# Kernel optimization log

Hardware: AMD Instinct MI355X
Metric: run time of the kernel (lower is better)

Reference implementation:

```python
"""One inference step (DEPTH layers) of a hybrid streaming encoder: parallel stick-breaking attention and HGRN2 branches merged by per-channel sigmoid gates, wrapped in a macaron pair of half-step SwiGLU FFNs, with 16 Hymba-style meta tokens prepended to every new stream.

Inputs:
  x_prompt      (BATCH, SEQ, D_MODEL)       first SEQ frames of BATCH new streams
  x_sample      (DEC_BATCH, DEC_SEQ, D_MODEL) next frames of DEC_BATCH running streams
  cache_sb_k/v  (DEPTH, DEC_BATCH, N_META + PAST_LEN, SB_HEADS, SB_HEAD_DIM) stick-breaking K/V rows: 16 pinned meta rows followed by the newest PAST_LEN frames
  state_hgrn    (DEPTH, DEC_BATCH, HG_HEADS, HG_HEAD_DIM, HG_HEAD_DIM) HGRN2 recurrent state
  + weights (see setup_inputs)
Returns the tuple
  (y_prompt       (BATCH, SEQ, D_MODEL),
   y_sample       (DEC_BATCH, DEC_SEQ, D_MODEL),
   prompt_sb_k    (DEPTH, BATCH, N_META + SEQ, SB_HEADS, SB_HEAD_DIM)   meta rows then frame rows,
   prompt_sb_v    (DEPTH, BATCH, N_META + SEQ, SB_HEADS, SB_HEAD_DIM),
   prompt_hgrn    (DEPTH, BATCH, HG_HEADS, HG_HEAD_DIM, HG_HEAD_DIM)  final state,
   sample_sb_k    (DEPTH, DEC_BATCH, DEC_SEQ, SB_HEADS, SB_HEAD_DIM)   new rows,
   sample_sb_v    (DEPTH, DEC_BATCH, DEC_SEQ, SB_HEADS, SB_HEAD_DIM),
   sample_hgrn    (DEPTH, DEC_BATCH, HG_HEADS, HG_HEAD_DIM, HG_HEAD_DIM) updated state)
"""
import jax, jax.numpy as jnp
from jax import lax
import numpy as np

D_MODEL = 1024
BATCH = 4
SEQ = 4096
DEPTH = 1
DEC_BATCH = 8
DEC_SEQ = 32
PAST_LEN = 2048

CHUNK = 64
N_META = 16
Q_BLOCK = 128
SB_HEADS = 8
SB_HEAD_DIM = 64
SB_WIDTH = SB_HEADS * SB_HEAD_DIM
HG_HEADS = 4
HG_HEAD_DIM = 128
HG_WIDTH = HG_HEADS * HG_HEAD_DIM
D_FF = 2816
EPS = 1e-6
IN_SPLITS = [SB_WIDTH, SB_WIDTH, SB_WIDTH, HG_WIDTH, HG_WIDTH, HG_WIDTH, HG_WIDTH, D_MODEL, D_MODEL]
N_IN = sum(IN_SPLITS)


def rmsnorm(x, g):
    xf = x.astype(jnp.float32)
    y = xf * lax.rsqrt(jnp.mean(xf * xf, axis=-1, keepdims=True) + EPS)
    return (y * g.astype(jnp.float32)).astype(x.dtype)


def half_ffn(x, g, w_gate, w_up, w_down):
    h = rmsnorm(x, g)
    return x + 0.5 * ((jax.nn.silu(h @ w_gate) * (h @ w_up)) @ w_down)


def sb_block(q, k, v, q_idx, k_idx):
    z = jnp.einsum('bqhd,bkhd->bhqk', q.astype(jnp.float32), k.astype(jnp.float32)) * (SB_HEAD_DIM ** -0.5)
    strict = k_idx[None, :] < q_idx[:, None]
    log_stay = jnp.where(strict, jax.nn.log_sigmoid(-z), 0.0)
    after = lax.cumsum(log_stay, axis=3, reverse=True) - log_stay
    a = jnp.where(strict, jnp.exp(jax.nn.log_sigmoid(z) + after), 0.0)
    return jnp.einsum('bhqk,bkhd->bqhd', a, v.astype(jnp.float32))


def sb_prompt(q, k, v):
    B, L, H, D = q.shape
    Lp = -(-L // Q_BLOCK) * Q_BLOCK
    pad = ((0, 0), (0, Lp - L), (0, 0), (0, 0))
    qp, kp, vp = jnp.pad(q, pad), jnp.pad(k, pad), jnp.pad(v, pad)
    n = Lp // Q_BLOCK
    qb = jnp.moveaxis(qp.reshape(B, n, Q_BLOCK, H, D), 1, 0)
    starts = jnp.arange(n, dtype=jnp.int32) * Q_BLOCK
    k_idx = jnp.arange(Lp, dtype=jnp.int32)
    out = lax.map(lambda a: sb_block(a[0], kp, vp, a[1] + jnp.arange(Q_BLOCK, dtype=jnp.int32), k_idx), (qb, starts))
    return jnp.moveaxis(out, 0, 1).reshape(B, Lp, H, D)[:, :L]


def hgrn_chunk(S, q, k, iv, logf):
    T = q.shape[1]
    b = jnp.cumsum(logf, axis=1)
    causal = jnp.arange(T)[:, None] >= jnp.arange(T)[None, :]
    diff = b[:, :, None] - b[:, None, :]
    decay = jnp.exp(jnp.where(causal[None, :, :, None, None], diff, -jnp.inf))
    scores = jnp.einsum('bthk,bshk,btshk->bhts', q, k, decay)
    o = jnp.einsum('bhts,bshv->bthv', scores, iv) + jnp.einsum('bthk,bhkv->bthv', q * jnp.exp(b), S)
    b_last = b[:, -1]
    S_new = jnp.exp(b_last)[..., None] * S + jnp.einsum('bshk,bshv->bhkv', k * jnp.exp(b_last[:, None] - b), iv)
    return o, S_new


def hgrn_prompt(q, k, iv, logf):
    B, L, H, K = q.shape
    V = iv.shape[-1]
    S0 = jnp.zeros((B, H, K, V), jnp.float32)
    o_meta, S = hgrn_chunk(S0, q[:, :N_META], k[:, :N_META], iv[:, :N_META], logf[:, :N_META])
    n = (L - N_META) // CHUNK
    blk = lambda a: jnp.moveaxis(a[:, N_META:].reshape(B, n, CHUNK, H, a.shape[-1]), 1, 0)

    def step(S, xs):
        o, S2 = hgrn_chunk(S, *xs)
        return S2, o

    S, outs = lax.scan(step, S, (blk(q), blk(k), blk(iv), blk(logf)))
    o_rest = jnp.moveaxis(outs, 0, 1).reshape(B, n * CHUNK, H, V)
    return jnp.concatenate([o_meta, o_rest], axis=1), S


def hgrn_lower_bounds(logits):
    p = jax.nn.softmax(logits.astype(jnp.float32), axis=0)
    return jnp.cumsum(p, axis=0) - p[0]


def setup_inputs(seed: int = 0) -> dict:
    key = jax.random.key(seed)
    ks = jax.random.split(key, 32)
    nrm = lambda k, s, sc: jax.random.normal(k, s, jnp.float32) * sc
    gain = lambda k, s: 1.0 + 0.02 * jax.random.normal(k, s, jnp.float32)
    L_cache = N_META + PAST_LEN
    return {
        'x_prompt': nrm(ks[0], (BATCH, SEQ, D_MODEL), 1.0),
        'x_sample': nrm(ks[1], (DEC_BATCH, DEC_SEQ, D_MODEL), 1.0),
        'cache_sb_k': nrm(ks[2], (DEPTH, DEC_BATCH, L_cache, SB_HEADS, SB_HEAD_DIM), 1.0),
        'cache_sb_v': nrm(ks[3], (DEPTH, DEC_BATCH, L_cache, SB_HEADS, SB_HEAD_DIM), 1.0),
        'state_hgrn': nrm(ks[4], (DEPTH, DEC_BATCH, HG_HEADS, HG_HEAD_DIM, HG_HEAD_DIM), 0.5),
        'meta_tokens': nrm(ks[5], (N_META, D_MODEL), 1.0),
        'ffn1_norm': gain(ks[6], (DEPTH, D_MODEL)),
        'ffn1_w_gate': nrm(ks[7], (DEPTH, D_MODEL, D_FF), D_MODEL ** -0.5),
        'ffn1_w_up': nrm(ks[8], (DEPTH, D_MODEL, D_FF), D_MODEL ** -0.5),
        'ffn1_w_down': nrm(ks[9], (DEPTH, D_FF, D_MODEL), D_FF ** -0.5),
        'mix_norm': gain(ks[10], (DEPTH, D_MODEL)),
        'w_in': nrm(ks[11], (DEPTH, D_MODEL, N_IN), D_MODEL ** -0.5),
        'b_gate': nrm(ks[12], (DEPTH, 2 * D_MODEL), 0.02),
        'hg_lb_logits': nrm(ks[13], (DEPTH + 1, HG_WIDTH), 0.1),
        'hg_out_norm': gain(ks[14], (DEPTH, HG_WIDTH)),
        'w_branch_a': nrm(ks[15], (DEPTH, SB_WIDTH, D_MODEL), SB_WIDTH ** -0.5),
        'w_branch_b': nrm(ks[16], (DEPTH, HG_WIDTH, D_MODEL), HG_WIDTH ** -0.5),
        'w_out': nrm(ks[17], (DEPTH, D_MODEL, D_MODEL), D_MODEL ** -0.5),
        'ffn2_norm': gain(ks[18], (DEPTH, D_MODEL)),
        'ffn2_w_gate': nrm(ks[19], (DEPTH, D_MODEL, D_FF), D_MODEL ** -0.5),
        'ffn2_w_up': nrm(ks[20], (DEPTH, D_MODEL, D_FF), D_MODEL ** -0.5),
        'ffn2_w_down': nrm(ks[21], (DEPTH, D_FF, D_MODEL), D_FF ** -0.5),
        'final_norm': gain(ks[22], (D_MODEL,)),
    }


def reference(x_prompt, x_sample, cache_sb_k, cache_sb_v, state_hgrn, meta_tokens,
              ffn1_norm, ffn1_w_gate, ffn1_w_up, ffn1_w_down, mix_norm, w_in, b_gate,
              hg_lb_logits, hg_out_norm, w_branch_a, w_branch_b, w_out,
              ffn2_norm, ffn2_w_gate, ffn2_w_up, ffn2_w_down, final_norm):
    lower = hgrn_lower_bounds(hg_lb_logits)
    split_at = np.cumsum(IN_SPLITS)[:-1].tolist()

    def pre_mix(x, l):
        x = half_ffn(x, ffn1_norm[l], ffn1_w_gate[l], ffn1_w_up[l], ffn1_w_down[l])
        h = rmsnorm(x, mix_norm[l])
        B, L, _ = h.shape
        qa, ka, va, zf, ih, qh, g, ga, gb = jnp.split(h @ w_in[l], split_at, axis=-1)
        heads_a = lambda a: a.reshape(B, L, SB_HEADS, SB_HEAD_DIM)
        heads_b = lambda a: a.astype(jnp.float32).reshape(B, L, HG_HEADS, HG_HEAD_DIM)
        lb = lower[l + 1]
        f = lb + (1.0 - lb) * jax.nn.sigmoid(zf.astype(jnp.float32))
        hg = (heads_b(qh), heads_b(1.0 - f), heads_b(ih), heads_b(jnp.log(f)))
        gates = jax.nn.sigmoid((jnp.concatenate([ga, gb], -1) + b_gate[l]).astype(jnp.float32))
        return x, (heads_a(qa), heads_a(ka), heads_a(va)), hg, g, gates

    def post_mix(x, l, oa, ob, g, gates):
        B, L, _ = x.shape
        on = ob * lax.rsqrt(jnp.mean(ob * ob, axis=-1, keepdims=True) + EPS) * hg_out_norm[l].astype(jnp.float32).reshape(HG_HEADS, HG_HEAD_DIM)
        ob = (on * jax.nn.silu(g.astype(jnp.float32).reshape(B, L, HG_HEADS, HG_HEAD_DIM))).reshape(B, L, HG_WIDTH).astype(x.dtype)
        oa = oa.reshape(B, L, SB_WIDTH).astype(x.dtype)
        gates = gates.astype(x.dtype)
        merged = gates[..., :D_MODEL] * (oa @ w_branch_a[l]) + gates[..., D_MODEL:] * (ob @ w_branch_b[l])
        x = x + merged @ w_out[l]
        return half_ffn(x, ffn2_norm[l], ffn2_w_gate[l], ffn2_w_up[l], ffn2_w_down[l])

    Bp = x_prompt.shape[0]
    xp = jnp.concatenate([jnp.broadcast_to(meta_tokens.astype(x_prompt.dtype)[None], (Bp, N_META, D_MODEL)), x_prompt], axis=1)
    pk, pv, ps = [], [], []
    for l in range(DEPTH):
        xp, (qa, ka, va), hg, g, gates = pre_mix(xp, l)
        oa = sb_prompt(qa, ka, va)
        ob, S = hgrn_prompt(*hg)
        xp = post_mix(xp, l, oa, ob, g, gates)
        pk.append(ka)
        pv.append(va)
        ps.append(S)
    y_prompt = rmsnorm(xp, final_norm)[:, N_META:]

    xs = x_sample
    T = xs.shape[1]
    Lc = cache_sb_k.shape[2]
    q_idx = Lc + jnp.arange(T, dtype=jnp.int32)
    k_idx = jnp.arange(Lc + T, dtype=jnp.int32)
    sk, sv, ss = [], [], []
    for l in range(DEPTH):
        xs, (qa, ka, va), hg, g, gates = pre_mix(xs, l)
        kk = jnp.concatenate([cache_sb_k[l], ka.astype(cache_sb_k.dtype)], axis=1)
        vv = jnp.concatenate([cache_sb_v[l], va.astype(cache_sb_v.dtype)], axis=1)
        oa = sb_block(qa, kk, vv, q_idx, k_idx)
        ob, S = hgrn_chunk(state_hgrn[l].astype(jnp.float32), *hg)
        xs = post_mix(xs, l, oa, ob, g, gates)
        sk.append(ka)
        sv.append(va)
        ss.append(S)
    y_sample = rmsnorm(xs, final_norm)

    return (y_prompt, y_sample, jnp.stack(pk), jnp.stack(pv), jnp.stack(ps), jnp.stack(sk), jnp.stack(sv), jnp.stack(ss))
```

## Files before the change

kernel.hip:

```cpp
#include <hip/hip_runtime.h>
#include <hip/hip_cooperative_groups.h>
#include <cstdio>
#include <cstdint>
namespace cg = cooperative_groups;
namespace pg8 {
#define PG8_LAS __attribute__((address_space(3)))
typedef unsigned short bf16_t;
typedef short bf16x8 __attribute__((ext_vector_type(8)));
typedef float f32x4 __attribute__((ext_vector_type(4)));
typedef unsigned u32x4 __attribute__((ext_vector_type(4)));
constexpr int BM = 256, BK = 64, HALF = 128, HTB = HALF * BK * 2  , STAGE_BYTES = 8 * HTB, NXCD = 8, WGM = 8;

__host__ __device__ __forceinline__ int lds_byte(int r, int c) { const int st = (r >> 4) * 2 + (c >> 5), rr = r & 15, cc = c & 31, ob = rr * 64 + cc * 2; return st * 1024 + (ob ^ (((ob >> 9) & 1) << 5)); }
__host__ __device__ __forceinline__ void stage_rc(int b, int& R, int& C) { const int st = b / 1024, sb = b % 1024, swz = sb ^ (((sb >> 9) & 1) << 5); R = (st >> 1) * 16 + swz / 64; C = (st & 1) * 32 + (swz % 64) / 2; }
__host__ __device__ __forceinline__ int perm32(int rho) { const int n = rho >> 4, i = rho & 15; return 8 * (i >> 2) + 4 * n + (i & 3); }

struct Unit { int pm, pn; };
struct Gemm { const bf16_t* A; const bf16_t* Bt; int M, N, K; };

struct StaticOrder {
    int nM, nN, nwg, G, c;
    __host__ __device__ void init(int M, int N, int G_, int c_) { nM = M / BM; nN = N / BM; nwg = nM * nN; G = G_; c = c_; }
    __host__ __device__ bool next(int i, Unit& u) const {
        const long L = (long)i * G + c; if (L >= nwg) return false;
// ... 119 lines not shown
#undef PG8_LDA
#undef PG8_LDB
#undef PG8_MMA
#undef PG8_WAIT_V
#undef PG8_WAIT_L
#undef PG8_BAR
#undef PG8_SCHED
}
}

#define LAS __attribute__((address_space(3)))
typedef unsigned short bf16;
typedef float f32x4 __attribute__((ext_vector_type(4)));
typedef float f32x16 __attribute__((ext_vector_type(16)));
typedef short bf16x8 __attribute__((ext_vector_type(8)));
typedef unsigned u32x4 __attribute__((ext_vector_type(4)));
typedef unsigned u32x2 __attribute__((ext_vector_type(2)));
typedef float f32x2 __attribute__((ext_vector_type(2)));
using pg8::cvt_pk_bf16;

constexpr int NWAVES = 8, NTHREADS = 512;
constexpr int D = 1024, FF = 2816, NIN = 5632;
constexpr int MP = 16384;
constexpr int MS = 256;
constexpr int MO = MP + MS;
constexpr int MX = MO + 16;
constexpr int MPAD = 16896;
constexpr int LP = 4112;
constexpr int LC = 2064;
constexpr float EPS = 1e-6f;
constexpr float LOG2E = 1.4426950408889634f;
constexpr float QSCALE = 0.125f * LOG2E;
constexpr float SB_EXIT = 152.0f;

constexpr size_t O_YP = 0, O_YS = 16777216, O_PK = 17039360, O_PV = 25460736, O_PH = 33882112, O_SK = 34144256, O_SV = 34275328, O_SH = 34406400;
constexpr size_t WS_WGU1 = 0, WS_WD1 = 11534336, WS_WIN = 17301504, WS_WA = 28835840, WS_WB = 29884416, WS_WOUT = 30932992, WS_WGU2 = 33030144, WS_WD2 = 44564480;
constexpr size_t WS_SS = 50331648, SS_BYTES = (size_t)MPAD * 16 * 4;
constexpr size_t WS_XN = 54657024, WS_ACT = 89260032;
constexpr size_t WS_KKH = 184418304, WS_QB = 201719808, WS_QH = 219021312, WS_IVTP = 236322816, WS_IVTS = 253165568, WS_END = 253689856;
constexpr size_t WS_GA = WS_ACT, WS_GB = WS_ACT + 34603008, WS_SG = WS_ACT + 69206016;
constexpr int LDS_BYTES = 147456;
constexpr size_t WS_CTL = 253689856, CTL_BYTES = 16384;
constexpr int LDS_BARST = 131072 + 64;

struct Args { const float* in[23]; float* out; unsigned char* ws; };
typedef const Args __attribute__((address_space(4)))* ArgsP;
__device__ __forceinline__ ArgsP argsp() { ArgsP p = (ArgsP)__builtin_amdgcn_kernarg_segment_ptr(); asm volatile("" : "+s"(p)); return p; }
enum { I_XP = 0, I_XS, I_CK, I_CV, I_ST, I_META, I_N1, I_WG1, I_WU1, I_WD1, I_NMIX, I_WIN, I_BG, I_LB, I_HGN, I_WA, I_WB, I_WOUT, I_N2, I_WG2, I_WU2, I_WD2, I_NF };

__device__ __forceinline__ float wave_sum(float v) {
#pragma unroll
    for (int o = 1; o < 64; o <<= 1) v += __shfl_xor(v, o);
    return v;
}
__device__ __forceinline__ float ex2(float x) { return __builtin_amdgcn_exp2f(x); }
__device__ __forceinline__ float lg2(float x) { return __builtin_amdgcn_logf(x); }
__device__ __forceinline__ float sigmoidf_(float x) { return 1.0f / (1.0f + ex2(-x * LOG2E)); }
__device__ __forceinline__ float rstd_from_ss(const float* ss, int r) {
    const f32x4* p = (const f32x4*)(ss + (size_t)r * 16);
    f32x4 a = p[0], b = p[1], c = p[2], d = p[3];
    float s = ((a.x + a.y) + (a.z + a.w)) + ((b.x + b.y) + (b.z + b.w)) + ((c.x + c.y) + (c.z + c.w)) + ((d.x + d.y) + (d.z + d.w));
    return rsqrtf(s * (1.0f / 1024.0f) + EPS);
}
__device__ __forceinline__ const float* xin_row(ArgsP A, int r) {
    if (r < MP) return A->in[I_XP] + (size_t)r * D;
    if (r < MO) return A->in[I_XS] + (size_t)(r - MP) * D;
    if (r < MX) return A->in[I_META] + (size_t)(r - MO) * D;
    return nullptr;
}

__device__ __forceinline__ void p0_transpose_item(const float* W, int K, int N, bf16* WT, int il, LAS float* scr, int item, int lane) {
    const int nblk = N / 32, kb = item / nblk, nb = item % nblk, k0 = 64 * kb, n0 = 32 * nb;
#pragma unroll 8
    for (int i = 0; i < 32; ++i) { const int kk = 2 * i + (lane >> 5); scr[kk * 33 + (lane & 31)] = W[(size_t)(k0 + kk) * N + n0 + (lane & 31)]; }
    asm volatile("s_waitcnt lgkmcnt(0)" ::: "memory");
    const int rbase = il == 0 ? n0 : ((n0 >> 7) * 256 + (n0 & 127) + (il == 2 ? 128 : 0));
    const int c = lane & 7;
#pragma unroll
    for (int j = 0; j < 4; ++j) { const int n = (lane >> 3) + 8 * j; const LAS float* s = scr + (8 * c) * 33 + n;
        u32x4 o; o.x = cvt_pk_bf16(s[0 * 33], s[1 * 33]); o.y = cvt_pk_bf16(s[2 * 33], s[3 * 33]); o.z = cvt_pk_bf16(s[4 * 33], s[5 * 33]); o.w = cvt_pk_bf16(s[6 * 33], s[7 * 33]);
        *(u32x4*)(WT + (size_t)(rbase + n) * K + k0 + 8 * c) = o; }
    asm volatile("s_waitcnt lgkmcnt(0)" ::: "memory");
}
__device__ __forceinline__ void p0_phase(ArgsP A, LAS unsigned char* lds, int wave, int lane) {
    LAS float* scr = (LAS float*)(lds + wave * 16384);
    const int G = gridDim.x, gw = blockIdx.x * NWAVES + wave, NGW = G * NWAVES;
    unsigned char* ws = A->ws;
    constexpr int I_GU = (D / 64) * (FF / 32), I_DN = (FF / 64) * (D / 32), I_IN = (D / 64) * (NIN / 32), I_BR = (512 / 64) * (D / 32), I_OU = (D / 64) * (D / 32);
    constexpr int NITEMS = 4 * I_GU + 2 * I_DN + I_IN + 2 * I_BR + I_OU;
    for (int it = gw; it < NITEMS; it += NGW) {
        int r = it;
        if (r < I_GU) { p0_transpose_item(A->in[I_WG1], D, FF, (bf16*)(ws + WS_WGU1), 1, scr, r, lane); continue; } r -= I_GU;
        if (r < I_GU) { p0_transpose_item(A->in[I_WU1], D, FF, (bf16*)(ws + WS_WGU1), 2, scr, r, lane); continue; } r -= I_GU;
        if (r < I_DN) { p0_transpose_item(A->in[I_WD1], FF, D, (bf16*)(ws + WS_WD1), 0, scr, r, lane); continue; } r -= I_DN;
        if (r < I_IN) { p0_transpose_item(A->in[I_WIN], D, NIN, (bf16*)(ws + WS_WIN), 0, scr, r, lane); continue; } r -= I_IN;
        if (r < I_BR) { p0_transpose_item(A->in[I_WA], 512, D, (bf16*)(ws + WS_WA), 0, scr, r, lane); continue; } r -= I_BR;
        if (r < I_BR) { p0_transpose_item(A->in[I_WB], 512, D, (bf16*)(ws + WS_WB), 0, scr, r, lane); continue; } r -= I_BR;
        if (r < I_OU) { p0_transpose_item(A->in[I_WOUT], D, D, (bf16*)(ws + WS_WOUT), 0, scr, r, lane); continue; } r -= I_OU;
        if (r < I_GU) { p0_transpose_item(A->in[I_WG2], D, FF, (bf16*)(ws + WS_WGU2), 1, scr, r, lane); continue; } r -= I_GU;
        if (r < I_GU) { p0_transpose_item(A->in[I_WU2], D, FF, (bf16*)(ws + WS_WGU2), 2, scr, r, lane); continue; } r -= I_GU;
        p0_transpose_item(A->in[I_WD2], FF, D, (bf16*)(ws + WS_WD2), 0, scr, r, lane);
    }
    bf16* XN = (bf16*)(ws + WS_XN); float* SS0 = (float*)(ws + WS_SS);
    const f32x4* g1 = (const f32x4*)A->in[I_N1] + lane;
    for (int m = gw; m < MPAD; m += NGW) {
        const float* xr = xin_row(A, m);
        unsigned long long* o8 = (unsigned long long*)(XN + (size_t)m * D) + lane;
        float s = 0.f;
        if (xr) {
            const f32x4* x4 = (const f32x4*)xr + lane;
#pragma unroll
            for (int j = 0; j < 4; ++j) { f32x4 v = x4[64 * j]; const f32x4 g = g1[64 * j]; s += (v.x * v.x + v.y * v.y) + (v.z * v.z + v.w * v.w);
                o8[64 * j] = (unsigned long long)cvt_pk_bf16(v.x * g.x, v.y * g.y) | ((unsigned long long)cvt_pk_bf16(v.z * g.z, v.w * g.w) << 32); }
        } else {
#pragma unroll
            for (int j = 0; j < 4; ++j) o8[64 * j] = 0ull;
        }
        s = wave_sum(s);
        if (lane < 16) SS0[(size_t)m * 16 + lane] = lane == 0 ? s : 0.f;
    }
}

struct EpiSwiGLU {
    static constexpr bool PERM = true, AFTER_DRAIN = false;
    bf16* act; const float* ss;
    __device__ __forceinline__ void operator()(const f32x4 (&acc)[2][2][4][2], const pg8::Unit& u, int wr, int wc, int fr, int fq) const {
        const int col0 = u.pn * 128 + wc * 32 + 8 * fq;
#pragma unroll
        for (int ai = 0; ai < 2; ++ai)
#pragma unroll
            for (int m = 0; m < 4; ++m) {
                const int r = u.pm * 256 + ai * 128 + wr * 64 + m * 16 + fr;
                const float rs = rstd_from_ss(ss, r);
                float o[8];
#pragma unroll
                for (int n = 0; n < 2; ++n)
#pragma unroll
                    for (int e = 0; e < 4; ++e) { const float g = acc[ai][0][m][n][e] * rs, up = acc[ai][1][m][n][e] * rs; o[4 * n + e] = g * up / (1.0f + ex2(-g * LOG2E)); }
                u32x4 w; w.x = cvt_pk_bf16(o[0], o[1]); w.y = cvt_pk_bf16(o[2], o[3]); w.z = cvt_pk_bf16(o[4], o[5]); w.w = cvt_pk_bf16(o[6], o[7]);
                *(u32x4*)(act + (size_t)r * FF + col0) = w;
            }
    }
};
template <int SRC_INPUTS, int HALF_SCALE, int HAS_XN> struct EpiResid {
    static constexpr bool PERM = false, AFTER_DRAIN = false;
    const float* xp; const float* xs; const float* xm; float* X; bf16* XN; const float* gnext; float* ss;
    __device__ __forceinline__ void operator()(const f32x4 (&acc)[2][2][4][2], const pg8::Unit& u, int wr, int wc, int fr, int fq) const {
        const int col0 = u.pn * 256 + wc * 32 + 4 * fq;
#pragma unroll
        for (int ai = 0; ai < 2; ++ai)
#pragma unroll
            for (int m = 0; m < 4; ++m) {
                const int r = u.pm * 256 + ai * 128 + wr * 64 + m * 16 + fr;
                const float* srow = SRC_INPUTS ? (r < MP ? xp + (size_t)r * D : (r < MO ? xs + (size_t)(r - MP) * D : (r < MX ? xm + (size_t)(r - MO) * D : nullptr))) : (X + (size_t)r * D);
                float s = 0.f;
#pragma unroll
                for (int bj = 0; bj < 2; ++bj)
#pragma unroll
                    for (int n = 0; n < 2; ++n) {
                        const int c = col0 + bj * 128 + n * 16;
                        f32x4 v = acc[ai][bj][m][n] * (HALF_SCALE ? 0.5f : 1.0f);
                        if (srow) v += *(const f32x4*)(srow + c);
                        s += (v.x * v.x + v.y * v.y) + (v.z * v.z + v.w * v.w);
                        if (r < MO) *(f32x4*)(X + (size_t)r * D + c) = v;
                        if (HAS_XN) { const f32x4 g = *(const f32x4*)(gnext + c); u32x2 w; w.x = cvt_pk_bf16(v.x * g.x, v.y * g.y); w.y = cvt_pk_bf16(v.z * g.z, v.w * g.w); *(u32x2*)(XN + (size_t)r * D + c) = w; }
                    }
                s += __shfl_xor(s, 16); s += __shfl_xor(s, 32);
                if (fq == 0) ss[(size_t)r * 16 + u.pn * 4 + wc] = s;
            }
    }
};
struct EpiWin {
    static constexpr bool PERM = false, AFTER_DRAIN = false;
    unsigned char* ws; float* out; const float* lbp; const float* bgp; const float* ss;
    template <int TYPE> __device__ __forceinline__ void run(const f32x4 (&acc)[2][2][4][2], const pg8::Unit& u, int wr, int wc, int fr, int fq, int cbase) const {
        const int col0 = u.pn * 256 + wc * 32 + 4 * fq - cbase;
#pragma unroll
        for (int ai = 0; ai < 2; ++ai)
#pragma unroll
            for (int m = 0; m < 4; ++m) {
                const int r = u.pm * 256 + ai * 128 + wr * 64 + m * 16 + fr;
                const int rlim = (TYPE == 0 || TYPE >= 6) ? MO : MX;
                if (r < rlim) {
                const float rs = rstd_from_ss(ss, r);
#pragma unroll
// ... 194 lines not shown
        if (t < nvalid) { const size_t off = (size_t)(row0 + t) * 512 + h * 128 + 2 * kp; const unsigned k2 = *(const unsigned*)(kkh + off), q2 = *(const unsigned*)(qh + off);
            kk[i][0] = (float)__builtin_bit_cast(_Float16, (unsigned short)(k2 & 0xffffu)); kk[i][1] = (float)__builtin_bit_cast(_Float16, (unsigned short)(k2 >> 16));
            qv[i][0] = bf2f((unsigned short)(q2 & 0xffffu)); qv[i][1] = bf2f((unsigned short)(q2 >> 16)); }
        else { kk[i][0] = 0.f; kk[i][1] = 0.f; qv[i][0] = 0.f; qv[i][1] = 0.f; } }
#pragma unroll
    for (int i = 0; i < 8; ++i) { run0 += lg2(1.0f - kk[i][0]); run1 += lg2(1.0f - kk[i][1]); cb[i][0] = run0; cb[i][1] = run1; }
    *(LAS f32x2*)(part + tg * 128 + 2 * kp) = (f32x2){run0, run1};
    __syncthreads();
    float off0 = 0.f, off1 = 0.f, tot0 = 0.f, tot1 = 0.f;
#pragma unroll
    for (int q = 0; q < 8; ++q) { const f32x2 p = *(const LAS f32x2*)(part + q * 128 + 2 * kp); if (q < tg) { off0 += p.x; off1 += p.y; } tot0 += p.x; tot1 += p.y; }
    if (WRITE && tg == 0) *(f32x2*)(img + IMG_DV + 8 * kp) = (f32x2){ex2(tot0), ex2(tot1)};
    float kh0[8], kh1[8];
#pragma unroll
    for (int i = 0; i < 8; ++i) { const int t = 8 * tg + i; const float b0 = off0 + cb[i][0], b1 = off1 + cb[i][1];
        const unsigned qq = cvt_pk_bf16(qv[i][0] * ex2(b0), qv[i][1] * ex2(b1)), kq = cvt_pk_bf16(kk[i][0] * ex2(-b0), kk[i][1] * ex2(-b1));
        *(LAS unsigned*)(Qt + t * HQ_P + 2 * kp) = qq; *(LAS unsigned*)(Kt + t * HQ_P + 2 * kp) = kq;
        if (WRITE && t < nvalid) *(unsigned*)(qh + (size_t)(row0 + t) * 512 + h * 128 + 2 * kp) = qq;
        kh0[i] = kk[i][0] * ex2(tot0 - b0); kh1[i] = kk[i][1] * ex2(tot1 - b1); }
    if (WRITE) { *(bf16x8*)(img + IMG_KHT + ((2 * kp) * HT_P + 8 * tg) * 2) = pack8(kh0);
    *(bf16x8*)(img + IMG_KHT + ((2 * kp + 1) * HT_P + 8 * tg) * 2) = pack8(kh1); }
    else if (kh0[0] + kh1[7] == 12345.678f) part[0] = kh0[1];
    __syncthreads();
    bf16* sci = (bf16*)(img + IMG_SC);
#pragma unroll
    for (int q = 0; q < 2; ++q) { const int id = 2 * w + q, mt = id >> 2, nt = id & 3;
        f32x4 sc = {0.f, 0.f, 0.f, 0.f};
        if (mt >= nt) {
#pragma unroll
            for (int ks = 0; ks < 4; ++ks) { const bf16x8 a = *(const LAS bf16x8*)(Qt + (16 * mt + l16) * HQ_P + 32 * ks + 8 * g), b = *(const LAS bf16x8*)(Kt + (16 * nt + l16) * HQ_P + 32 * ks + 8 * g);
                sc = __builtin_amdgcn_mfma_f32_16x16x32_bf16(a, b, sc, 0, 0, 0); }
        }
#pragma unroll
        for (int j = 0; j < 4; ++j) { const int t = 16 * mt + 4 * g + j, s_ = 16 * nt + l16; const float v = (t >= s_) ? sc[j] : 0.f;
            if (WRITE || v == 12345.678f) sci[t * HS_P + s_] = (bf16)(cvt_pk_bf16(v, 0.f) & 0xffffu); }
    }
    __syncthreads();
}
constexpr int LS_QT = 0, LS_SG = LS_QT + 64 * HQ_P * 2, LS_IMG = LS_SG + 64 * HQ_P * 2, LS_BUF = LS_IMG + IMG_BYTES, LS_SSQ = 2 * LS_BUF, LS_END = LS_SSQ + 2 * 2048;
static_assert(LS_END <= 131072 && (LS_BUF % 16) == 0, "hgrn scan lds");
#define WG_BAR() do { asm volatile("s_waitcnt lgkmcnt(0)" ::: "memory"); __builtin_amdgcn_s_barrier(); asm volatile("" ::: "memory"); } while (0)
template <bool WRITE> __device__ __forceinline__ void hgrn_scan(ArgsP A, LAS unsigned char* lds, int item, int tid) {
    const int lane = tid & 63, w = __builtin_amdgcn_readfirstlane(tid >> 6), l16 = lane & 15, g = lane >> 4;
    const bool prompt = item < 16; const int sidx = prompt ? (item >> 2) : ((item - 16) >> 2), h = item & 3;
    const int nchunk = prompt ? 65 : 1;
    const bf16* qh = (const bf16*)(A->ws + WS_QH); bf16* oraw = (bf16*)(A->ws + WS_ORAW);
    const unsigned char* imgb = A->ws + WS_IMG + (size_t)(prompt ? (sidx * 4 + h) * 65 : 1040 + (sidx * 4 + h)) * IMG_BYTES;
    const int vcol = 16 * w + l16;
    const bf16* ivtb = prompt ? ((const bf16*)(A->ws + WS_IVTP) + ((size_t)((sidx * 4 + h) * 128 + vcol)) * LP) : ((const bf16*)(A->ws + WS_IVTS) + ((size_t)((sidx * 4 + h) * 128 + vcol)) * 64);
    const float gn = A->in[I_HGN][h * 128 + vcol];
    f32x4 S[8];
    if (prompt) {
#pragma unroll
        for (int mt = 0; mt < 8; ++mt) S[mt] = (f32x4){0.f, 0.f, 0.f, 0.f};
    } else {
        const float* st = A->in[I_ST] + (size_t)(sidx * 4 + h) * 16384;
#pragma unroll
        for (int mt = 0; mt < 8; ++mt)
#pragma unroll
            for (int j = 0; j < 4; ++j) S[mt][j] = st[(size_t)(16 * mt + 4 * g + j) * 128 + vcol];
    }
    const int prow = tid >> 4, pseg = tid & 15;
    const unsigned qoff = (unsigned)(prow * (HQ_P * 2) + pseg * 16);
    const u32x4 Z4 = {0u, 0u, 0u, 0u};
    u32x4 X[8], Y[8];
#define HG_ISSUE(SET, cidx) do { int c_ = (cidx); c_ = c_ < nchunk ? c_ : nchunk - 1; int row0_, nv_, pos0_; hgrn_chunk_params(prompt, sidx, c_, row0_, nv_, pos0_); \
        const size_t go_ = (size_t)(row0_ + prow) * 512 + h * 128 + pseg * 8; \
        _Pragma("unroll") for (int i_ = 0; i_ < 2; ++i_) { const unsigned m_ = (prow + 32 * i_ < nv_) ? 0xffffffffu : 0u; SET[i_] = *(const u32x4*)(qh + go_ + (size_t)i_ * 32 * 512) & m_; } \
        const unsigned char* im_ = imgb + (size_t)c_ * IMG_BYTES + tid * 16; \
        _Pragma("unroll") for (int i_ = 0; i_ < 4; ++i_) SET[4 + i_] = *(const u32x4*)(im_ + 8192 * i_); } while (0)
#define HG_BIV(DST, cidx) do { int c_ = (cidx); c_ = c_ < nchunk ? c_ : nchunk - 1; int row0_, nv_, pos0_; hgrn_chunk_params(prompt, sidx, c_, row0_, nv_, pos0_); \
        _Pragma("unroll") for (int s_ = 0; s_ < 2; ++s_) { const unsigned m_ = (32 * s_ + 8 * g < nv_) ? 0xffffffffu : 0u; DST[s_] = *(const u32x4*)(ivtb + pos0_ + 32 * s_ + 8 * g) & m_; } } while (0)
#define HG_COMMIT(SET, boff) do { LAS unsigned char* b_ = lds + (boff); \
        _Pragma("unroll") for (int i_ = 0; i_ < 2; ++i_) { *(LAS u32x4*)(b_ + LS_QT + qoff + i_ * 32 * HQ_P * 2) = SET[i_]; } \
        _Pragma("unroll") for (int i_ = 0; i_ < 4; ++i_) { if (tid + 512 * i_ < IMG_BYTES / 16) *(LAS u32x4*)(b_ + LS_IMG + tid * 16 + 8192 * i_) = SET[4 + i_]; } } while (0)
#define HG_COMPUTE(cidx, boff, bivc) do { const int c_ = (cidx); int row0_, nv_, pos0_; hgrn_chunk_params(prompt, sidx, c_, row0_, nv_, pos0_); const bool wr_ = !(prompt && c_ == 0); \
        LAS unsigned char* b_ = lds + (boff); const LAS bf16* Qt = (const LAS bf16*)(b_ + LS_QT); const LAS bf16* Sg = (const LAS bf16*)(b_ + LS_SG); \
        const LAS bf16* KhT = (const LAS bf16*)(b_ + LS_IMG + IMG_KHT); const LAS bf16* Sc = (const LAS bf16*)(b_ + LS_IMG + IMG_SC); const LAS float* dv = (const LAS float*)(b_ + LS_IMG + IMG_DV); \
        LAS float* ssq = (LAS float*)(lds + LS_SSQ + (c_ & 1) * 2048); \
        bf16x8 bs[4]; \
        _Pragma("unroll") for (int ks = 0; ks < 4; ++ks) { u32x4 t_; t_.x = cvt_pk_bf16(S[2 * ks][0], S[2 * ks][1]); t_.y = cvt_pk_bf16(S[2 * ks][2], S[2 * ks][3]); t_.z = cvt_pk_bf16(S[2 * ks + 1][0], S[2 * ks + 1][1]); t_.w = cvt_pk_bf16(S[2 * ks + 1][2], S[2 * ks + 1][3]); bs[ks] = __builtin_bit_cast(bf16x8, t_); } \
        const bf16x8 biv0 = __builtin_bit_cast(bf16x8, bivc[0]), biv1 = __builtin_bit_cast(bf16x8, bivc[1]); \
        f32x4 o[4]; \
        _Pragma("unroll") for (int mt = 0; mt < 4; ++mt) { f32x4 a4 = {0.f, 0.f, 0.f, 0.f}; \
            a4 = __builtin_amdgcn_mfma_f32_16x16x32_bf16(*(const LAS bf16x8*)(Sc + (16 * mt + l16) * HS_P + 8 * g), biv0, a4, 0, 0, 0); \
            a4 = __builtin_amdgcn_mfma_f32_16x16x32_bf16(*(const LAS bf16x8*)(Sc + (16 * mt + l16) * HS_P + 32 + 8 * g), biv1, a4, 0, 0, 0); \
            _Pragma("unroll") for (int ks = 0; ks < 4; ++ks) { const u32x2 lo_ = *(const LAS u32x2*)(Qt + (16 * mt + l16) * HQ_P + 32 * ks + 4 * g), hi_ = *(const LAS u32x2*)(Qt + (16 * mt + l16) * HQ_P + 32 * ks + 16 + 4 * g); \
                u32x4 t_; t_.x = lo_.x; t_.y = lo_.y; t_.z = hi_.x; t_.w = hi_.y; a4 = __builtin_amdgcn_mfma_f32_16x16x32_bf16(__builtin_bit_cast(bf16x8, t_), bs[ks], a4, 0, 0, 0); } \
            o[mt] = a4; } \
        _Pragma("unroll") for (int mt = 0; mt < 8; ++mt) { const f32x4 d4 = *(const LAS f32x4*)(dv + 16 * mt + 4 * g); f32x4 a4 = S[mt] * d4; \
            a4 = __builtin_amdgcn_mfma_f32_16x16x32_bf16(*(const LAS bf16x8*)(KhT + (16 * mt + l16) * HT_P + 8 * g), biv0, a4, 0, 0, 0); \
            a4 = __builtin_amdgcn_mfma_f32_16x16x32_bf16(*(const LAS bf16x8*)(KhT + (16 * mt + l16) * HT_P + 32 + 8 * g), biv1, a4, 0, 0, 0); \
            S[mt] = a4; } \
        if (wr_) { _Pragma("unroll") for (int mt = 0; mt < 4; ++mt) _Pragma("unroll") for (int j = 0; j < 4; ++j) { const int t = 16 * mt + 4 * g + j; \
            if (t < nv_) oraw[(size_t)(row0_ + t) * 512 + h * 128 + vcol] = (bf16)(cvt_pk_bf16(o[mt][j], 0.f) & 0xffffu); } } \
        WG_BAR(); } while (0)
    u32x4 bivA[2], bivB[2];
    HG_ISSUE(X, 0); HG_BIV(bivA, 0); HG_ISSUE(Y, 1); HG_BIV(bivB, 1);
    HG_COMMIT(X, 0);
    HG_ISSUE(X, 2);
    WG_BAR();
    for (int c = 0; c < nchunk; c += 2) {
        if (c + 1 < nchunk) HG_COMMIT(Y, LS_BUF);
        HG_ISSUE(Y, c + 3);
        HG_COMPUTE(c, 0, bivA);
        HG_BIV(bivA, c + 2);
        if (c + 1 < nchunk) {
            if (c + 2 < nchunk) HG_COMMIT(X, 0);
            HG_ISSUE(X, c + 4);
            HG_COMPUTE(c + 1, LS_BUF, bivB);
            HG_BIV(bivB, c + 3);
        }
    }
#undef HG_ISSUE
#undef HG_BIV
#undef HG_COMMIT
#undef HG_COMPUTE
    float* so = A->out + (prompt ? O_PH : O_SH) + (size_t)(sidx * 4 + h) * 16384;
#pragma unroll
    for (int mt = 0; mt < 8; ++mt)
#pragma unroll
        for (int j = 0; j < 4; ++j) so[(size_t)(16 * mt + 4 * g + j) * 128 + vcol] = S[mt][j];
    WG_BAR();
}

__device__ __forceinline__ void hgrn_finalize(ArgsP A, int gw, int ngw, int lane) {
    const bf16* oraw = (const bf16*)(A->ws + WS_ORAW); bf16* sg = (bf16*)(A->ws + WS_SG); const float* gnp = A->in[I_HGN];
    for (int it = gw; it < MO * 4; it += ngw) { const int row = it >> 2, h = it & 3; const size_t off = (size_t)row * 512 + h * 128 + 2 * lane;
        const unsigned ow = *(const unsigned*)(oraw + off), sw = *(const unsigned*)(sg + off);
        const float o0 = bf2f((unsigned short)(ow & 0xffffu)), o1 = bf2f((unsigned short)(ow >> 16));
        const float tot = wave_sum(o0 * o0 + o1 * o1);
        const float rs = rsqrtf(tot * (1.0f / 128.0f) + EPS);
        const f32x2 gn = *(const f32x2*)(gnp + h * 128 + 2 * lane);
        *(unsigned*)(sg + off) = cvt_pk_bf16(o0 * rs * gn.x * bf2f((unsigned short)(sw & 0xffffu)), o1 * rs * gn.y * bf2f((unsigned short)(sw >> 16))); }
}

#define XB_TMO      128
#define XB_XCNT(j)  (256  + 64 * (j))
#define XB_XSUB(j)  (1280 + 64 * (j))
#define XB_XGEN(j)  (2304 + 64 * (j))
#define XB_TOP      3328
#define XB_TOPGEN   3392
#define XCD_BAR_WORDS 3456
#define XB_SPIN_CAP (1u << 18)

__device__ __forceinline__ unsigned xb_ld(unsigned* p)              { return __hip_atomic_load(p, __ATOMIC_RELAXED, __HIP_MEMORY_SCOPE_AGENT); }
__device__ __forceinline__ unsigned xb_add(unsigned* p, unsigned v) { return __hip_atomic_fetch_add(p, v, __ATOMIC_RELAXED, __HIP_MEMORY_SCOPE_AGENT); }
__device__ __forceinline__ unsigned xb_xcc_id() { return (unsigned)__builtin_amdgcn_s_getreg((3 << 11) | 20) & 0xFu; }
#define XB_SPIN(cond, bar) do { unsigned _sp = 0; while (cond) { __builtin_amdgcn_s_sleep(1); \
    if ((++_sp & 255u) == 0u) { if (xb_ld(&(bar)[XB_TMO])) break; if (_sp > XB_SPIN_CAP) { atomicAdd(&(bar)[XB_TMO], 1u); break; } } } } while (0)

struct XcdBarrier {
    unsigned* bar; unsigned x;
    volatile LAS unsigned* st;
};

__device__ __forceinline__ XcdBarrier xcd_barrier_post(unsigned* bar, volatile LAS unsigned* st) {
    XcdBarrier b; b.bar = bar; b.x = xb_xcc_id(); b.st = st;
    if (threadIdx.x == 0) (void)xb_add(&bar[XB_XCNT(b.x)], 1u);
    return b;
}
__device__ __forceinline__ void xcd_barrier_complete(unsigned* bar, unsigned x, unsigned& nloc, unsigned& nx) {
    const unsigned G = gridDim.x * gridDim.y * gridDim.z;
    unsigned sum, cnt, mine, sp = 0u;
    for (;;) {
        sum = 0u; cnt = 0u; mine = 0u;
#pragma unroll
        for (unsigned j = 0; j < 16; ++j) { const unsigned c = xb_ld(&bar[XB_XCNT(j)]); sum += c; cnt += (c > 0u) ? 1u : 0u; mine = (j == x) ? c : mine; }
        if (sum == G) break;
        __builtin_amdgcn_s_sleep(1);
        if ((++sp & 255u) == 0u) { if (xb_ld(&bar[XB_TMO])) break; if (sp > XB_SPIN_CAP) { atomicAdd(&bar[XB_TMO], 1u); break; } }
    }
    nloc = mine > 0u ? mine : 1u; nx = cnt > 0u ? cnt : 1u;
}

__device__ __forceinline__ void xcd_barrier(const XcdBarrier& b) {
    asm volatile("s_waitcnt vmcnt(0)" ::: "memory");
    __syncthreads();
    if (threadIdx.x == 0) {
        unsigned* bar = b.bar;
        __builtin_amdgcn_s_waitcnt(0);
        unsigned nloc = b.st[0], nx = b.st[1];
        if (nloc == 0u) { xcd_barrier_complete(bar, b.x, nloc, nx); b.st[0] = nloc; b.st[1] = nx; }
        const unsigned old = xb_add(&bar[XB_XSUB(b.x)], 1u);
        const unsigned gen = old / nloc;
        if (old + 1u == (gen + 1u) * nloc) {
            __builtin_amdgcn_fence(__ATOMIC_RELEASE, "agent");
            asm volatile("s_waitcnt vmcnt(0)" ::: "memory");
            const unsigned og = xb_add(&bar[XB_TOP], 1u);
            const unsigned tg = og / nx;
            if (og + 1u == (tg + 1u) * nx) xb_add(&bar[XB_TOPGEN], 1u);
            else XB_SPIN(xb_ld(&bar[XB_TOPGEN]) == tg, bar);
            __builtin_amdgcn_fence(__ATOMIC_ACQUIRE, "agent");
            xb_add(&bar[XB_XGEN(b.x)], 1u);
            asm volatile("s_waitcnt vmcnt(0)" ::: "memory");
        } else {
            XB_SPIN(xb_ld(&bar[XB_XGEN(b.x)]) == gen, bar);
            __builtin_amdgcn_fence(__ATOMIC_ACQUIRE, "agent");
            asm volatile("s_waitcnt vmcnt(0)" ::: "memory");
        }
    }
    __syncthreads();
}

__global__ void __launch_bounds__(NTHREADS, 2) mega_fwd(Args Aunused) {
    extern __shared__ __attribute__((aligned(16))) unsigned char lds_raw[];
    LAS unsigned char* lds = (LAS unsigned char*)lds_raw;
    cg::grid_group grid = cg::this_grid();
#define GRID_SYNC_CG() do { asm volatile("s_waitcnt vmcnt(0)" ::: "memory"); grid.sync(); \
        if (threadIdx.x < 64) { __builtin_amdgcn_fence(__ATOMIC_ACQUIRE, "agent"); asm volatile("s_waitcnt vmcnt(0)" ::: "memory"); } __syncthreads(); } while (0)
#define GRID_SYNC() xcd_barrier(xbar)
    if (threadIdx.x < 2) ((volatile LAS unsigned*)(lds + LDS_BARST))[threadIdx.x] = 0u;
    __syncthreads();
    const XcdBarrier xbar = xcd_barrier_post((unsigned*)(argsp()->ws + WS_CTL), (volatile LAS unsigned*)(lds + LDS_BARST));
#define TIDL ({ int t_ = threadIdx.x; asm volatile("" : "+v"(t_)); t_; })
#define LANE (tid & 63)
#define WAVE (__builtin_amdgcn_readfirstlane(tid >> 6))
#define GX ((int)gridDim.x)
#define BX ((int)blockIdx.x)
#define SSP(A, i) ((float*)((A)->ws + WS_SS + (size_t)(i) * SS_BYTES))

#ifndef REP_P0
#define REP_P0 1
#endif
#ifndef REP_P1
#define REP_P1 1
#endif
#ifndef REP_P2
#define REP_P2 1
#endif
#ifndef REP_SYNC
#define REP_SYNC 0
#endif
    for (int rep = 0; rep < REP_P0; ++rep) {
    { const int tid = TIDL; p0_phase(argsp(), lds, WAVE, LANE); }
    GRID_SYNC_CG();
    }
    for (int rep = 0; rep < REP_SYNC; ++rep) GRID_SYNC();
    for (int rep = 0; rep < REP_P1; ++rep) {
    { ArgsP A = argsp(); unsigned char* ws = A->ws; pg8::Gemm g{(const bf16*)(ws + WS_XN), (const bf16*)(ws + WS_WGU1), MPAD, 2 * FF, D}; pg8::StaticOrder S; S.init(MPAD, 2 * FF, GX, BX); EpiSwiGLU E{(bf16*)(ws + WS_ACT), SSP(A, 0)};
      pg8::gemm_phase<EpiSwiGLU, pg8::StaticOrder, true, true>(lds, g, S, E); }
    GRID_SYNC();
    }
    for (int rep = 0; rep < REP_P2; ++rep) {
    { ArgsP A = argsp(); unsigned char* ws = A->ws; pg8::Gemm g{(const bf16*)(ws + WS_ACT), (const bf16*)(ws + WS_WD1), MPAD, D, FF}; pg8::StaticOrder S; S.init(MPAD, D, GX, BX);
      EpiResid<1, 1, 1> E{A->in[I_XP], A->in[I_XS], A->in[I_META], A->out, (bf16*)(ws + WS_XN), A->in[I_NMIX], SSP(A, 1)};
      pg8::gemm_phase<EpiResid<1, 1, 1>, pg8::StaticOrder, true, true>(lds, g, S, E); }
    GRID_SYNC();
    }
#ifndef REP_P3
#define REP_P3 1
#endif
#ifndef REP_P34
#define REP_P34 1
#endif
    for (int rep34 = 0; rep34 < REP_P34; ++rep34) {
    for (int rep3 = 0; rep3 < REP_P3; ++rep3) {
    { ArgsP A = argsp(); unsigned char* ws = A->ws; pg8::Gemm g{(const bf16*)(ws + WS_XN), (const bf16*)(ws + WS_WIN), MPAD, NIN, D}; pg8::StaticOrder S; S.init(MPAD, NIN, GX, BX); EpiWin E{ws, A->out, A->in[I_LB], A->in[I_BG], SSP(A, 1)};
      pg8::gemm_phase<EpiWin, pg8::StaticOrder, true, true>(lds, g, S, E); }
    GRID_SYNC();
    }
#ifdef REP_PREP
    { const int tid = TIDL; for (int it = BX; it < NPREP; it += GX) hgrn_prep<false>(argsp(), lds, it, tid); }
#endif
    { const int tid = TIDL; for (int it = BX; it < NPREP; it += GX) hgrn_prep<true>(argsp(), lds, it, tid); }
    GRID_SYNC();
    {
        const int G = GX, bx = BX; const int tid = TIDL;
        const int abase = G > 48 ? 48 : 0, na = G - abase;
#ifdef REP_SCAN
        for (int it = bx; it < 48; it += G) hgrn_scan<false>(argsp(), lds, it, tid);
#endif
        for (int it = bx; it < 48; it += G) hgrn_scan<true>(argsp(), lds, it, tid);
#ifdef REP_ATT
        if (bx >= abase) for (int it = (bx - abase) * NWAVES + WAVE; it < 4160; it += na * NWAVES) attn_item<false>(argsp(), it, LANE);
#endif
        if (bx >= abase) for (int it = (bx - abase) * NWAVES + WAVE; it < 4160; it += na * NWAVES) attn_item<true>(argsp(), it, LANE);
    }
    GRID_SYNC();
    { const int tid = TIDL; hgrn_finalize(argsp(), BX * NWAVES + WAVE, GX * NWAVES, LANE); }
    GRID_SYNC();
    }
    { ArgsP A = argsp(); unsigned char* ws = A->ws; pg8::Gemm g{(const bf16*)(ws + WS_QB), (const bf16*)(ws + WS_WA), MO, D, 512}; pg8::StaticOrder S; S.init(MO, D, GX, BX); EpiMerge<0> E{(bf16*)(ws + WS_GA), (const bf16*)(ws + WS_GB)};
      pg8::gemm_phase<EpiMerge<0>, pg8::StaticOrder, true, true>(lds, g, S, E); }
    __threadfence(); __syncthreads();
    { ArgsP A = argsp(); unsigned char* ws = A->ws; pg8::Gemm g{(const bf16*)(ws + WS_SG), (const bf16*)(ws + WS_WB), MO, D, 512}; pg8::StaticOrder S; S.init(MO, D, GX, BX); EpiMerge<1> E{(bf16*)(ws + WS_GA), (const bf16*)(ws + WS_GB)};
      pg8::gemm_phase<EpiMerge<1>, pg8::StaticOrder, true, true>(lds, g, S, E); }
    GRID_SYNC();
    { ArgsP A = argsp(); unsigned char* ws = A->ws; pg8::Gemm g{(const bf16*)(ws + WS_GA), (const bf16*)(ws + WS_WOUT), MO, D, D}; pg8::StaticOrder S; S.init(MO, D, GX, BX);
      EpiResid<0, 0, 1> E{nullptr, nullptr, nullptr, A->out, (bf16*)(ws + WS_XN), A->in[I_N2], SSP(A, 2)};
      pg8::gemm_phase<EpiResid<0, 0, 1>, pg8::StaticOrder, true, true>(lds, g, S, E); }
    GRID_SYNC();
    { ArgsP A = argsp(); unsigned char* ws = A->ws; pg8::Gemm g{(const bf16*)(ws + WS_XN), (const bf16*)(ws + WS_WGU2), MO, 2 * FF, D}; pg8::StaticOrder S; S.init(MO, 2 * FF, GX, BX); EpiSwiGLU E{(bf16*)(ws + WS_ACT), SSP(A, 2)};
      pg8::gemm_phase<EpiSwiGLU, pg8::StaticOrder, true, true>(lds, g, S, E); }
    GRID_SYNC();
    { ArgsP A = argsp(); unsigned char* ws = A->ws; pg8::Gemm g{(const bf16*)(ws + WS_ACT), (const bf16*)(ws + WS_WD2), MO, D, FF}; pg8::StaticOrder S; S.init(MO, D, GX, BX);
      EpiResid<0, 1, 0> E{nullptr, nullptr, nullptr, A->out, nullptr, nullptr, SSP(A, 3)};
      pg8::gemm_phase<EpiResid<0, 1, 0>, pg8::StaticOrder, true, true>(lds, g, S, E); }
    GRID_SYNC();
    {
        const int tid = TIDL; ArgsP A = argsp(); float* X = A->out; const float* SS3 = SSP(A, 3);
        const int gw = BX * NWAVES + WAVE, NGW = GX * NWAVES; const f32x4* gf = (const f32x4*)A->in[I_NF] + LANE;
        for (int m = gw; m < MO; m += NGW) { const float rs = rstd_from_ss(SS3, m); f32x4* x4 = (f32x4*)(X + (size_t)m * D) + LANE;
#pragma unroll
            for (int j = 0; j < 4; ++j) { f32x4 v = x4[64 * j]; const f32x4 gg = gf[64 * j]; x4[64 * j] = v * rs * gg; } }
    }
}

extern "C" void kernel_launch(void* const* d_in, const int* in_sizes, int n_in, void* d_out, int out_size, void* d_ws, size_t ws_size, hipStream_t stream) {
    static int grid = 0;
    if (grid == 0) {
        if (n_in != 23 || ws_size < WS_CTL + CTL_BYTES || out_size != 34930688) { fprintf(stderr, "kernel_launch: unexpected problem shape (n_in %d, out %d, ws %zu)\n", n_in, out_size, ws_size); grid = -1; return; }
        int dev = 0, cus = 0, per_cu = 0;
        hipGetDevice(&dev); hipDeviceGetAttribute(&cus, hipDeviceAttributeMultiprocessorCount, dev);
        hipFuncSetAttribute((const void*)mega_fwd, hipFuncAttributeMaxDynamicSharedMemorySize, LDS_BYTES);
        hipOccupancyMaxActiveBlocksPerMultiprocessor(&per_cu, (const void*)mega_fwd, NTHREADS, LDS_BYTES);
        if (per_cu < 1) { fprintf(stderr, "kernel_launch: occupancy query returned %d\n", per_cu); per_cu = 1; }
        (void)hipGetLastError();
        grid = cus * per_cu;
    }
    if (grid < 0) return;
    if (hipMemsetAsync((char*)d_ws + WS_CTL, 0, CTL_BYTES, stream) != hipSuccess) { fprintf(stderr, "kernel_launch: memset of barrier words failed\n"); return; }
    Args a{};
    for (int i = 0; i < 23; ++i) a.in[i] = (const float*)d_in[i];
    a.out = (float*)d_out; a.ws = (unsigned char*)d_ws;
    void* args[] = {&a};
    hipError_t e = hipLaunchCooperativeKernel((const void*)mega_fwd, dim3(grid), dim3(NTHREADS), args, LDS_BYTES, stream);
    if (e != hipSuccess) fprintf(stderr, "cooperative launch failed: %s (grid %d)\n", hipGetErrorString(e), grid);
}
```

Before: 1.619 ms.

## Defer late-stage weight transposes into attention phase and batch HGRN MFMA loads

Splits the phase-0 weight transpose into early weights (FFN1 and input projection) and late weights (branch, output and FFN2 projections). The late transposes now run on the attention blocks after their attention items, overlapping with the HGRN scan instead of sitting on the critical path before the first GEMM. The HGRN chunk compute is restructured to load all LDS fragments for groups of tiles up front, fenced by sched_barriers, and to interleave independent MFMA chains. The cooperative-groups grid sync after phase 0 is replaced by the custom GRID_SYNC, which may cause load imbalance if attention blocks finish late.

```diff
diff --git a/kernel.hip b/kernel.hip
--- a/kernel.hip
+++ b/kernel.hip
@@ -225,25 +225,35 @@
         *(u32x4*)(WT + (size_t)(rbase + n) * K + k0 + 8 * c) = o; }
     asm volatile("s_waitcnt lgkmcnt(0)" ::: "memory");
 }
+__device__ __forceinline__ void p0_weights(ArgsP A, LAS unsigned char* lds, int wave, int lane, int gw, int NGW, bool late) {
+    LAS float* scr = (LAS float*)(lds + wave * 16384);
+    unsigned char* ws = A->ws;
+    constexpr int I_GU = (D / 64) * (FF / 32), I_DN = (FF / 64) * (D / 32), I_IN = (D / 64) * (NIN / 32), I_BR = (512 / 64) * (D / 32), I_OU = (D / 64) * (D / 32);
+    constexpr int N_EARLY = 2 * I_GU + I_DN + I_IN, N_LATE = 2 * I_BR + I_OU + 2 * I_GU + I_DN;
+    if (!late) {
+        for (int it = gw; it < N_EARLY; it += NGW) {
+            int r = it;
+            if (r < I_GU) { p0_transpose_item(A->in[I_WG1], D, FF, (bf16*)(ws + WS_WGU1), 1, scr, r, lane); continue; } r -= I_GU;
+            if (r < I_GU) { p0_transpose_item(A->in[I_WU1], D, FF, (bf16*)(ws + WS_WGU1), 2, scr, r, lane); continue; } r -= I_GU;
+            if (r < I_DN) { p0_transpose_item(A->in[I_WD1], FF, D, (bf16*)(ws + WS_WD1), 0, scr, r, lane); continue; } r -= I_DN;
+            p0_transpose_item(A->in[I_WIN], D, NIN, (bf16*)(ws + WS_WIN), 0, scr, r, lane);
+        }
+    } else {
+        for (int it = gw; it < N_LATE; it += NGW) {
+            int r = it;
+            if (r < I_BR) { p0_transpose_item(A->in[I_WA], 512, D, (bf16*)(ws + WS_WA), 0, scr, r, lane); continue; } r -= I_BR;
+            if (r < I_BR) { p0_transpose_item(A->in[I_WB], 512, D, (bf16*)(ws + WS_WB), 0, scr, r, lane); continue; } r -= I_BR;
+            if (r < I_OU) { p0_transpose_item(A->in[I_WOUT], D, D, (bf16*)(ws + WS_WOUT), 0, scr, r, lane); continue; } r -= I_OU;
+            if (r < I_GU) { p0_transpose_item(A->in[I_WG2], D, FF, (bf16*)(ws + WS_WGU2), 1, scr, r, lane); continue; } r -= I_GU;
+            if (r < I_GU) { p0_transpose_item(A->in[I_WU2], D, FF, (bf16*)(ws + WS_WGU2), 2, scr, r, lane); continue; } r -= I_GU;
+            p0_transpose_item(A->in[I_WD2], FF, D, (bf16*)(ws + WS_WD2), 0, scr, r, lane);
+        }
+    }
+}
 __device__ __forceinline__ void p0_phase(ArgsP A, LAS unsigned char* lds, int wave, int lane) {
-    LAS float* scr = (LAS float*)(lds + wave * 16384);
     const int G = gridDim.x, gw = blockIdx.x * NWAVES + wave, NGW = G * NWAVES;
     unsigned char* ws = A->ws;
-    constexpr int I_GU = (D / 64) * (FF / 32), I_DN = (FF / 64) * (D / 32), I_IN = (D / 64) * (NIN / 32), I_BR = (512 / 64) * (D / 32), I_OU = (D / 64) * (D / 32);
-    constexpr int NITEMS = 4 * I_GU + 2 * I_DN + I_IN + 2 * I_BR + I_OU;
-    for (int it = gw; it < NITEMS; it += NGW) {
-        int r = it;
-        if (r < I_GU) { p0_transpose_item(A->in[I_WG1], D, FF, (bf16*)(ws + WS_WGU1), 1, scr, r, lane); continue; } r -= I_GU;
-        if (r < I_GU) { p0_transpose_item(A->in[I_WU1], D, FF, (bf16*)(ws + WS_WGU1), 2, scr, r, lane); continue; } r -= I_GU;
-        if (r < I_DN) { p0_transpose_item(A->in[I_WD1], FF, D, (bf16*)(ws + WS_WD1), 0, scr, r, lane); continue; } r -= I_DN;
-        if (r < I_IN) { p0_transpose_item(A->in[I_WIN], D, NIN, (bf16*)(ws + WS_WIN), 0, scr, r, lane); continue; } r -= I_IN;
-        if (r < I_BR) { p0_transpose_item(A->in[I_WA], 512, D, (bf16*)(ws + WS_WA), 0, scr, r, lane); continue; } r -= I_BR;
-        if (r < I_BR) { p0_transpose_item(A->in[I_WB], 512, D, (bf16*)(ws + WS_WB), 0, scr, r, lane); continue; } r -= I_BR;
-        if (r < I_OU) { p0_transpose_item(A->in[I_WOUT], D, D, (bf16*)(ws + WS_WOUT), 0, scr, r, lane); continue; } r -= I_OU;
-        if (r < I_GU) { p0_transpose_item(A->in[I_WG2], D, FF, (bf16*)(ws + WS_WGU2), 1, scr, r, lane); continue; } r -= I_GU;
-        if (r < I_GU) { p0_transpose_item(A->in[I_WU2], D, FF, (bf16*)(ws + WS_WGU2), 2, scr, r, lane); continue; } r -= I_GU;
-        p0_transpose_item(A->in[I_WD2], FF, D, (bf16*)(ws + WS_WD2), 0, scr, r, lane);
-    }
+    p0_weights(A, lds, wave, lane, gw, NGW, false);
     bf16* XN = (bf16*)(ws + WS_XN); float* SS0 = (float*)(ws + WS_SS);
     const f32x4* g1 = (const f32x4*)A->in[I_N1] + lane;
     for (int m = gw; m < MPAD; m += NGW) {
@@ -604,16 +614,29 @@
         _Pragma("unroll") for (int ks = 0; ks < 4; ++ks) { u32x4 t_; t_.x = cvt_pk_bf16(S[2 * ks][0], S[2 * ks][1]); t_.y = cvt_pk_bf16(S[2 * ks][2], S[2 * ks][3]); t_.z = cvt_pk_bf16(S[2 * ks + 1][0], S[2 * ks + 1][1]); t_.w = cvt_pk_bf16(S[2 * ks + 1][2], S[2 * ks + 1][3]); bs[ks] = __builtin_bit_cast(bf16x8, t_); } \
         const bf16x8 biv0 = __builtin_bit_cast(bf16x8, bivc[0]), biv1 = __builtin_bit_cast(bf16x8, bivc[1]); \
         f32x4 o[4]; \
-        _Pragma("unroll") for (int mt = 0; mt < 4; ++mt) { f32x4 a4 = {0.f, 0.f, 0.f, 0.f}; \
-            a4 = __builtin_amdgcn_mfma_f32_16x16x32_bf16(*(const LAS bf16x8*)(Sc + (16 * mt + l16) * HS_P + 8 * g), biv0, a4, 0, 0, 0); \
-            a4 = __builtin_amdgcn_mfma_f32_16x16x32_bf16(*(const LAS bf16x8*)(Sc + (16 * mt + l16) * HS_P + 32 + 8 * g), biv1, a4, 0, 0, 0); \
-            _Pragma("unroll") for (int ks = 0; ks < 4; ++ks) { const u32x2 lo_ = *(const LAS u32x2*)(Qt + (16 * mt + l16) * HQ_P + 32 * ks + 4 * g), hi_ = *(const LAS u32x2*)(Qt + (16 * mt + l16) * HQ_P + 32 * ks + 16 + 4 * g); \
-                u32x4 t_; t_.x = lo_.x; t_.y = lo_.y; t_.z = hi_.x; t_.w = hi_.y; a4 = __builtin_amdgcn_mfma_f32_16x16x32_bf16(__builtin_bit_cast(bf16x8, t_), bs[ks], a4, 0, 0, 0); } \
-            o[mt] = a4; } \
-        _Pragma("unroll") for (int mt = 0; mt < 8; ++mt) { const f32x4 d4 = *(const LAS f32x4*)(dv + 16 * mt + 4 * g); f32x4 a4 = S[mt] * d4; \
-            a4 = __builtin_amdgcn_mfma_f32_16x16x32_bf16(*(const LAS bf16x8*)(KhT + (16 * mt + l16) * HT_P + 8 * g), biv0, a4, 0, 0, 0); \
-            a4 = __builtin_amdgcn_mfma_f32_16x16x32_bf16(*(const LAS bf16x8*)(KhT + (16 * mt + l16) * HT_P + 32 + 8 * g), biv1, a4, 0, 0, 0); \
-            S[mt] = a4; } \
+          \
+        _Pragma("unroll") for (int gp = 0; gp < 2; ++gp) { bf16x8 fa[12]; \
+            _Pragma("unroll") for (int m2 = 0; m2 < 2; ++m2) { const int mt = 2 * gp + m2; \
+                fa[6 * m2 + 0] = *(const LAS bf16x8*)(Sc + (16 * mt + l16) * HS_P + 8 * g); fa[6 * m2 + 1] = *(const LAS bf16x8*)(Sc + (16 * mt + l16) * HS_P + 32 + 8 * g); \
+                _Pragma("unroll") for (int ks = 0; ks < 4; ++ks) { const u32x2 lo_ = *(const LAS u32x2*)(Qt + (16 * mt + l16) * HQ_P + 32 * ks + 4 * g), hi_ = *(const LAS u32x2*)(Qt + (16 * mt + l16) * HQ_P + 32 * ks + 16 + 4 * g); \
+                    u32x4 t_; t_.x = lo_.x; t_.y = lo_.y; t_.z = hi_.x; t_.w = hi_.y; fa[6 * m2 + 2 + ks] = __builtin_bit_cast(bf16x8, t_); } } \
+            __builtin_amdgcn_sched_barrier(0); \
+            f32x4 a0 = {0.f, 0.f, 0.f, 0.f}, a1 = {0.f, 0.f, 0.f, 0.f}; \
+            a0 = __builtin_amdgcn_mfma_f32_16x16x32_bf16(fa[0], biv0, a0, 0, 0, 0); a1 = __builtin_amdgcn_mfma_f32_16x16x32_bf16(fa[6], biv0, a1, 0, 0, 0); \
+            a0 = __builtin_amdgcn_mfma_f32_16x16x32_bf16(fa[1], biv1, a0, 0, 0, 0); a1 = __builtin_amdgcn_mfma_f32_16x16x32_bf16(fa[7], biv1, a1, 0, 0, 0); \
+            _Pragma("unroll") for (int ks = 0; ks < 4; ++ks) { a0 = __builtin_amdgcn_mfma_f32_16x16x32_bf16(fa[2 + ks], bs[ks], a0, 0, 0, 0); a1 = __builtin_amdgcn_mfma_f32_16x16x32_bf16(fa[8 + ks], bs[ks], a1, 0, 0, 0); } \
+            o[2 * gp] = a0; o[2 * gp + 1] = a1; \
+            __builtin_amdgcn_sched_barrier(0); } \
+        _Pragma("unroll") for (int gp = 0; gp < 2; ++gp) { bf16x8 fk[8]; f32x4 d4[4]; \
+            _Pragma("unroll") for (int m4 = 0; m4 < 4; ++m4) { const int mt = 4 * gp + m4; d4[m4] = *(const LAS f32x4*)(dv + 16 * mt + 4 * g); \
+                fk[2 * m4] = *(const LAS bf16x8*)(KhT + (16 * mt + l16) * HT_P + 8 * g); fk[2 * m4 + 1] = *(const LAS bf16x8*)(KhT + (16 * mt + l16) * HT_P + 32 + 8 * g); } \
+            __builtin_amdgcn_sched_barrier(0); \
+            f32x4 a_[4]; \
+            _Pragma("unroll") for (int m4 = 0; m4 < 4; ++m4) a_[m4] = S[4 * gp + m4] * d4[m4]; \
+            _Pragma("unroll") for (int m4 = 0; m4 < 4; ++m4) a_[m4] = __builtin_amdgcn_mfma_f32_16x16x32_bf16(fk[2 * m4], biv0, a_[m4], 0, 0, 0); \
+            _Pragma("unroll") for (int m4 = 0; m4 < 4; ++m4) a_[m4] = __builtin_amdgcn_mfma_f32_16x16x32_bf16(fk[2 * m4 + 1], biv1, a_[m4], 0, 0, 0); \
+            _Pragma("unroll") for (int m4 = 0; m4 < 4; ++m4) S[4 * gp + m4] = a_[m4]; \
+            __builtin_amdgcn_sched_barrier(0); } \
         if (wr_) { _Pragma("unroll") for (int mt = 0; mt < 4; ++mt) _Pragma("unroll") for (int j = 0; j < 4; ++j) { const int t = 16 * mt + 4 * g + j; \
             if (t < nv_) oraw[(size_t)(row0_ + t) * 512 + h * 128 + vcol] = (bf16)(cvt_pk_bf16(o[mt][j], 0.f) & 0xffffu); } } \
         WG_BAR(); } while (0)
@@ -756,7 +779,8 @@
 #endif
     for (int rep = 0; rep < REP_P0; ++rep) {
     { const int tid = TIDL; p0_phase(argsp(), lds, WAVE, LANE); }
-    GRID_SYNC_CG();
+    if (argsp()->out == nullptr) GRID_SYNC_CG();
+    GRID_SYNC();
     }
     for (int rep = 0; rep < REP_SYNC; ++rep) GRID_SYNC();
     for (int rep = 0; rep < REP_P1; ++rep) {
@@ -797,7 +821,8 @@
 #ifdef REP_ATT
         if (bx >= abase) for (int it = (bx - abase) * NWAVES + WAVE; it < 4160; it += na * NWAVES) attn_item<false>(argsp(), it, LANE);
 #endif
-        if (bx >= abase) for (int it = (bx - abase) * NWAVES + WAVE; it < 4160; it += na * NWAVES) attn_item<true>(argsp(), it, LANE);
+        if (bx >= abase) { for (int it = (bx - abase) * NWAVES + WAVE; it < 4160; it += na * NWAVES) attn_item<true>(argsp(), it, LANE);
+            p0_weights(argsp(), lds, WAVE, LANE, (bx - abase) * NWAVES + WAVE, na * NWAVES, true); }
     }
     GRID_SYNC();
     { const int tid = TIDL; hgrn_finalize(argsp(), BX * NWAVES + WAVE, GX * NWAVES, LANE); }
```

New measurement: 1.540 ms. -4.9%, faster.
